# Optimization experiments

Hardware: AMD Instinct MI355X
Metric: run time of the kernel (lower is better)

The kernel has to match this reference:

```python
import math
import jax
import jax.numpy as jnp
from jax import lax

D_MODEL = 1024
BATCH = 1
SEQ = 16384
DEPTH = 4
DEC_BATCH = 8
DEC_SEQ = 64
PAST_LEN = 2048

CHUNK = 64
N_MIXERS = 2
N_GDN_LAYERS = (DEPTH + 1) // 2
N_SB_LAYERS = DEPTH // 2
MEM_TOKENS = 256
MEM_HEADS = 4
MEM_HEAD_DIM = 64
MEM_WIDTH = MEM_HEADS * MEM_HEAD_DIM
GDN_HEAD_DIM = 128
GDN_HEADS = 6
GDN_WIDTH = GDN_HEADS * GDN_HEAD_DIM
GDN_CONV = 4
GDN_CONV_CH = 3 * GDN_WIDTH
GDN_TOK_IN = 4 * GDN_WIDTH + 2 * GDN_HEADS
GDN_IN = GDN_TOK_IN + MEM_WIDTH
GDN_MIX = GDN_WIDTH + MEM_WIDTH
SB_HEAD_DIM = 128
SB_HEADS = 4
SB_WIDTH = SB_HEADS * SB_HEAD_DIM
SB_TOK_IN = 3 * SB_WIDTH
SB_IN = SB_TOK_IN + MEM_WIDTH
SB_MIX = SB_WIDTH + MEM_WIDTH
SB_BLOCK = 128
D_FF = 4 * D_MODEL
NORM_EPS = 1e-6


def rms_norm(x, gain):
    xf = x.astype(jnp.float32)
    y = xf * lax.rsqrt(jnp.mean(xf * xf, axis=-1, keepdims=True) + NORM_EPS)
    return (y * gain.astype(jnp.float32)).astype(x.dtype)


def l2_norm(x):
    xf = x.astype(jnp.float32)
    return (xf * lax.rsqrt(jnp.sum(xf * xf, axis=-1, keepdims=True) + NORM_EPS)).astype(x.dtype)


def causal_conv_silu(x, buf, w):
    t = x.shape[1]
    xp = jnp.concatenate([buf.astype(x.dtype), x], axis=1)
    y = xp[:, 0:t] * w[0]
    for j in range(1, GDN_CONV):
        y = y + xp[:, j:j + t] * w[j]
    return jax.nn.silu(y), xp[:, -(GDN_CONV - 1):]


def gdn_chunked(q, k, v, beta, g, s0, chunk):
    f32 = jnp.float32
    b, t, h, dk = q.shape
    dv = v.shape[-1]
    n = t // chunk

    def blocks(a):
        a = a.astype(f32).reshape((b, n, chunk, h) + a.shape[3:])
        return jnp.swapaxes(jnp.moveaxis(a, 2, 3), 0, 1)

    qc, kc, vc = blocks(q), blocks(k), blocks(v)
    bc = blocks(beta)
    gc = jnp.cumsum(blocks(g), axis=-1)
    idx = jnp.arange(chunk)
    causal = idx[:, None] >= idx[None, :]
    strict = idx[:, None] > idx[None, :]
    diff = gc[..., :, None] - gc[..., None, :]
    decay = jnp.where(causal, jnp.exp(jnp.where(causal, diff, 0.0)), 0.0)
    kb = kc * bc[..., None]
    lower = jnp.einsum('nbhid,nbhjd->nbhij', kb, kc) * jnp.where(strict, decay, 0.0)
    lhs = lower + jnp.eye(chunk, dtype=f32)
    rhs = jnp.concatenate([vc * bc[..., None], kb * jnp.exp(gc)[..., None]], axis=-1)
    sol = lax.linalg.triangular_solve(lhs, rhs, left_side=True, lower=True, unit_diagonal=True)
    u, w = sol[..., :dv], sol[..., dv:]
    a_intra = jnp.einsum('nbhid,nbhjd->nbhij', qc, kc) * decay
    q_dec = qc * jnp.exp(gc)[..., None]
    k_dec = kc * jnp.exp(gc[..., -1:] - gc)[..., None]
    g_last = jnp.exp(gc[..., -1])[..., None, None]

    def step(s, inp):
        u_c, w_c, a_c, qd_c, kd_c, gl_c = inp
        v_new = u_c - jnp.einsum('bhck,bhkv->bhcv', w_c, s)
        o_c = jnp.einsum('bhck,bhkv->bhcv', qd_c, s) + jnp.einsum('bhij,bhjv->bhiv', a_c, v_new)
        s = s * gl_c + jnp.einsum('bhck,bhcv->bhkv', kd_c, v_new)
        return s, o_c

    s_fin, o = lax.scan(step, s0.astype(f32), (u, w, a_intra, q_dec, k_dec, g_last))
    o = jnp.moveaxis(jnp.swapaxes(o, 0, 1), 2, 3).reshape(b, t, h, dv)
    return o, s_fin


def gdn_mixer(tok, conv_buf, s0, conv_w, a_log, dt_bias, o_gain):
    b, t, _ = tok.shape
    tw = GDN_WIDTH
    qkv_raw = tok[..., :3 * tw]
    z = tok[..., 3 * tw:4 * tw]
    b_raw = tok[..., 4 * tw:4 * tw + GDN_HEADS]
    a_raw = tok[..., 4 * tw + GDN_HEADS:]
    qkv, new_buf = causal_conv_silu(qkv_raw, conv_buf, conv_w)
    q, k, v = (u.reshape(b, t, GDN_HEADS, GDN_HEAD_DIM) for u in jnp.split(qkv, 3, axis=-1))
    q = l2_norm(q) * (GDN_HEAD_DIM ** -0.5)
    k = l2_norm(k)
    beta = jax.nn.sigmoid(b_raw.astype(jnp.float32))
    g = -jnp.exp(a_log.astype(jnp.float32)) * jax.nn.softplus(a_raw.astype(jnp.float32) + dt_bias.astype(jnp.float32))
    o, s_new = gdn_chunked(q, k, v, beta, g, s0, min(CHUNK, t))
    o = rms_norm(o.astype(tok.dtype), o_gain) * jax.nn.silu(z.reshape(b, t, GDN_HEADS, GDN_HEAD_DIM))
    return o.reshape(b, t, tw), new_buf, s_new.astype(tok.dtype)


def sb_qkv(tok, q_gain, k_gain):
    b, t, _ = tok.shape
    q, k, v = (u.reshape(b, t, SB_HEADS, SB_HEAD_DIM) for u in jnp.split(tok, 3, axis=-1))
    return rms_norm(q, q_gain) * (SB_HEAD_DIM ** -0.5), rms_norm(k, k_gain), v


def sb_attend(q, k_dg, v_dg, k_off, v_off):
    f32 = jnp.float32
    qn = q.shape[1]
    idx = jnp.arange(qn)
    strict = idx[:, None] > idx[None, :]
    incl = (idx[:, None] >= idx[None, :]).astype(f32)
    z_d = jnp.einsum('bqhd,bshd->bhqs', q, k_dg).astype(f32)
    m_d = jnp.where(strict, jnp.log1p(jnp.exp(z_d)), 0.0)
    c_d = jnp.einsum('bhqj,js->bhqs', m_d, incl)
    a_d = jnp.where(strict, jnp.exp(z_d - c_d), 0.0)
    out = jnp.einsum('bhqs,bshd->bqhd', a_d.astype(v_dg.dtype), v_dg)
    if k_off is not None:
        nb = k_off.shape[1]
        bi = jnp.arange(SB_BLOCK)
        incl_b = (bi[:, None] >= bi[None, :]).astype(f32)
        ni = jnp.arange(nb)
        later = (ni[:, None] > ni[None, :]).astype(f32)
        z_o = jnp.einsum('bqhd,bnshd->bhqns', q, k_off).astype(f32)
        m_o = jnp.log1p(jnp.exp(z_o))
        c_o = jnp.einsum('bhqnj,js->bhqns', m_o, incl_b)
        suf = jnp.einsum('bhqm,mn->bhqn', c_o[..., 0], later) + c_d[..., 0:1]
        a_o = jnp.exp(z_o - c_o - suf[..., None])
        out = out + jnp.einsum('bhqns,bnshd->bqhd', a_o.astype(v_off.dtype), v_off)
    return out


def sb_prompt(q, k, v):
    b, t, h, d = q.shape
    nb = t // SB_BLOCK
    outs = []
    for i in range(nb):
        lo, hi = i * SB_BLOCK, (i + 1) * SB_BLOCK
        if i == 0:
            k_off, v_off = None, None
        else:
            k_off = k[:, :lo].reshape(b, i, SB_BLOCK, h, d)
            v_off = v[:, :lo].reshape(b, i, SB_BLOCK, h, d)
        outs.append(sb_attend(q[:, lo:hi], k[:, lo:hi], v[:, lo:hi], k_off, v_off))
    return jnp.concatenate(outs, axis=1).reshape(b, t, h * d)


def memory_kv(mem, norm_g, w_kv, k_gain):
    b, m, _ = mem.shape
    kv = rms_norm(mem, norm_g) @ w_kv
    k, v = jnp.split(kv, 2, axis=-1)
    k = rms_norm(k.reshape(b, m, MEM_HEADS, MEM_HEAD_DIM), k_gain)
    return k, v.reshape(b, m, MEM_HEADS, MEM_HEAD_DIM)


def memory_attend(mq, mk, mv, q_gain):
    b, t, _ = mq.shape
    q = rms_norm(mq.reshape(b, t, MEM_HEADS, MEM_HEAD_DIM), q_gain)
    s = jnp.einsum('bthd,bmhd->bhtm', q, mk.astype(q.dtype)).astype(jnp.float32) * (MEM_HEAD_DIM ** -0.5)
    p = jax.nn.softmax(s, axis=-1).astype(q.dtype)
    return jnp.einsum('bhtm,bmhd->bthd', p, mv.astype(q.dtype)).reshape(b, t, MEM_WIDTH)


def sq_relu_mlp(h, w_up, w_down):
    a = jax.nn.relu(h @ w_up)
    return (a * a) @ w_down


def setup_inputs(seed: int = 0) -> dict:
    key = jax.random.key(seed)
    ks = jax.random.split(key, 27)
    f32 = jnp.float32
    nrm = lambda k, shape, s=1.0: s * jax.random.normal(k, shape, f32)
    gain = lambda k, shape: 1.0 + 0.02 * jax.random.normal(k, shape, f32)
    dt = jnp.exp(jax.random.uniform(ks[19], (N_GDN_LAYERS, GDN_HEADS), f32) * (math.log(0.1) - math.log(0.001)) + math.log(0.001))
    return {
        'x_prompt': nrm(ks[0], (BATCH, SEQ, D_MODEL)),
        'x_sample': nrm(ks[1], (DEC_BATCH, DEC_SEQ, D_MODEL)),
        'state_gdn_conv': nrm(ks[2], (N_GDN_LAYERS, DEC_BATCH, GDN_CONV - 1, GDN_CONV_CH)),
        'state_gdn_s': nrm(ks[3], (N_GDN_LAYERS, DEC_BATCH, GDN_HEADS, GDN_HEAD_DIM, GDN_HEAD_DIM), 0.1),
        'cache_sb_k': nrm(ks[4], (N_SB_LAYERS, DEC_BATCH, PAST_LEN, SB_HEADS, SB_HEAD_DIM)),
        'cache_sb_v': nrm(ks[5], (N_SB_LAYERS, DEC_BATCH, PAST_LEN, SB_HEADS, SB_HEAD_DIM)),
        'cache_mem_k': nrm(ks[6], (DEPTH, DEC_BATCH, MEM_TOKENS, MEM_HEADS, MEM_HEAD_DIM)),
        'cache_mem_v': nrm(ks[7], (DEPTH, DEC_BATCH, MEM_TOKENS, MEM_HEADS, MEM_HEAD_DIM)),
        'mem_prompt': nrm(ks[8], (BATCH, MEM_TOKENS, D_MODEL)),
        'norm_mix': gain(ks[9], (DEPTH, D_MODEL)),
        'norm_mem': gain(ks[10], (DEPTH, D_MODEL)),
        'norm_ffn': gain(ks[11], (DEPTH, D_MODEL)),
        'w_in_gdn': nrm(ks[12], (N_GDN_LAYERS, D_MODEL, GDN_IN), D_MODEL ** -0.5),
        'w_in_sb': nrm(ks[13], (N_SB_LAYERS, D_MODEL, SB_IN), D_MODEL ** -0.5),
        'w_mem_kv': nrm(ks[14], (DEPTH, D_MODEL, 2 * MEM_WIDTH), D_MODEL ** -0.5),
        'mem_q_gain': gain(ks[15], (DEPTH, MEM_HEAD_DIM)),
        'mem_k_gain': gain(ks[16], (DEPTH, MEM_HEAD_DIM)),
        'gdn_conv_w': nrm(ks[17], (N_GDN_LAYERS, GDN_CONV, GDN_CONV_CH), GDN_CONV ** -0.5),
        'gdn_a_log': jnp.log(jax.random.uniform(ks[18], (N_GDN_LAYERS, GDN_HEADS), f32, 1.0, 16.0)),
        'gdn_dt_bias': dt + jnp.log(-jnp.expm1(-dt)),
        'gdn_o_gain': gain(ks[20], (N_GDN_LAYERS, GDN_HEAD_DIM)),
        'sb_q_gain': gain(ks[21], (N_SB_LAYERS, SB_HEAD_DIM)),
        'sb_k_gain': gain(ks[22], (N_SB_LAYERS, SB_HEAD_DIM)),
        'w_out_gdn': nrm(ks[23], (N_GDN_LAYERS, GDN_MIX, D_MODEL), GDN_MIX ** -0.5),
        'w_out_sb': nrm(ks[26], (N_SB_LAYERS, SB_MIX, D_MODEL), SB_MIX ** -0.5),
        'w_up': nrm(ks[24], (DEPTH, D_MODEL, D_FF), D_MODEL ** -0.5),
        'w_down': nrm(ks[25], (DEPTH, D_FF, D_MODEL), D_FF ** -0.5),
    }


def reference(x_prompt, x_sample, state_gdn_conv, state_gdn_s, cache_sb_k, cache_sb_v, cache_mem_k, cache_mem_v,
              mem_prompt, norm_mix, norm_mem, norm_ffn, w_in_gdn, w_in_sb, w_mem_kv, mem_q_gain, mem_k_gain,
              gdn_conv_w, gdn_a_log, gdn_dt_bias, gdn_o_gain, sb_q_gain, sb_k_gain, w_out_gdn, w_out_sb, w_up, w_down):
    yp, ys = x_prompt, x_sample
    bp = x_prompt.shape[0]
    bs, t_new = x_sample.shape[0], x_sample.shape[1]
    past = cache_sb_k.shape[2]
    n_past_blk = past // SB_BLOCK
    pc, pst, pk, pv, pmk, pmv = [], [], [], [], [], []
    sc, sst, sk, sv = [], [], [], []
    for i in range(DEPTH):
        j = i // N_MIXERS
        mk, mv = memory_kv(mem_prompt, norm_mem[i], w_mem_kv[i], mem_k_gain[i])
        pmk.append(mk)
        pmv.append(mv)
# ... rest of the reference not shown
```

## Files before the change

kernel.hip:

```cpp
#include <hip/hip_runtime.h>
#include <hip/hip_cooperative_groups.h>
#include <cstdio>
#include <cstdint>
namespace cg = cooperative_groups;

typedef unsigned short bf16_t;
typedef short bf16x8 __attribute__((ext_vector_type(8)));
typedef float f32x16 __attribute__((ext_vector_type(16)));
typedef float f32x4 __attribute__((ext_vector_type(4)));
typedef unsigned u4 __attribute__((ext_vector_type(4)));
typedef unsigned u2 __attribute__((ext_vector_type(2)));
#define DEVI __device__ __forceinline__
__device__ __forceinline__ u4 mk4(unsigned a, unsigned b, unsigned c, unsigned d) { u4 r; r.x = a; r.y = b; r.z = c; r.w = d; return r; }
__device__ __forceinline__ u2 mk2(unsigned a, unsigned b) { u2 r; r.x = a; r.y = b; return r; }
#define MFMA32(a, b, c) __builtin_amdgcn_mfma_f32_32x32x16_bf16((a), (b), (c), 0, 0, 0)
#define LDS_BARRIER() do { asm volatile("s_waitcnt lgkmcnt(0)" ::: "memory"); __builtin_amdgcn_s_barrier(); } while (0)
#define GLOAD16(dst, ptr) asm volatile("global_load_dwordx4 %0, %1, off" : "=&v"(dst) : "v"(ptr) : "memory")
#define VMWAIT(n) asm volatile("s_waitcnt vmcnt(" #n ")" ::: "memory")
#define MFMA16(a, b, c) __builtin_amdgcn_mfma_f32_16x16x32_bf16((a), (b), (c), 0, 0, 0)

constexpr int DM = 1024, TP = 16384, TS = 512, TA = TP + TS, DFF = 4096;
constexpr int NP_GDN = 3456, NP_SB = 1792, MQ_GDN = 3200, MQ_SB = 1536;
constexpr int NCHUNK = 264, NITEM = NCHUNK * 6;
constexpr float EPS = 1e-6f;
// ... 164 lines not shown
  }
  base += tot;
}

DEVI void norm_row(const float* __restrict__ src, const float* __restrict__ gain, bf16_t* __restrict__ dst, int lane) {
  float4 v[4]; float ss = 0.f;
#pragma unroll
  for (int i = 0; i < 4; ++i) { v[i] = *(const float4*)(src + lane * 4 + 256 * i); ss += v[i].x * v[i].x + v[i].y * v[i].y + v[i].z * v[i].z + v[i].w * v[i].w; }
  ss = wave_sum(ss);
  const float sc = rsqrtf(ss * (1.f / 1024.f) + EPS);
#pragma unroll
  for (int i = 0; i < 4; ++i) {
    const float4 g = *(const float4*)(gain + lane * 4 + 256 * i);
    u2 o; o.x = pk2(v[i].x * sc * g.x, v[i].y * sc * g.y); o.y = pk2(v[i].z * sc * g.z, v[i].w * sc * g.w);
    *(u2*)(dst + lane * 4 + 256 * i) = o;
  }
}

DEVI void norm_row2(const float* __restrict__ s0, const float* __restrict__ s1, const float* __restrict__ gain, bf16_t* __restrict__ d0, bf16_t* __restrict__ d1, int lane) {
  float4 v[4], w[4]; float ss = 0.f, tt = 0.f;
#pragma unroll
  for (int i = 0; i < 4; ++i) { v[i] = *(const float4*)(s0 + lane * 4 + 256 * i); w[i] = *(const float4*)(s1 + lane * 4 + 256 * i); }
#pragma unroll
  for (int i = 0; i < 4; ++i) { ss += v[i].x * v[i].x + v[i].y * v[i].y + v[i].z * v[i].z + v[i].w * v[i].w; tt += w[i].x * w[i].x + w[i].y * w[i].y + w[i].z * w[i].z + w[i].w * w[i].w; }
#pragma unroll
  for (int o = 32; o >= 1; o >>= 1) { ss += __shfl_xor(ss, o); tt += __shfl_xor(tt, o); }
  const float sc = rsqrtf(ss * (1.f / 1024.f) + EPS), tc = rsqrtf(tt * (1.f / 1024.f) + EPS);
#pragma unroll
  for (int i = 0; i < 4; ++i) {
    const float4 g = *(const float4*)(gain + lane * 4 + 256 * i);
    u2 o; o.x = pk2(v[i].x * sc * g.x, v[i].y * sc * g.y); o.y = pk2(v[i].z * sc * g.z, v[i].w * sc * g.w);
    *(u2*)(d0 + lane * 4 + 256 * i) = o;
    u2 q; q.x = pk2(w[i].x * tc * g.x, w[i].y * tc * g.y); q.y = pk2(w[i].z * tc * g.z, w[i].w * tc * g.w);
    *(u2*)(d1 + lane * 4 + 256 * i) = q;
  }
}
DEVI void norm_all(const float* __restrict__ Y, const float* __restrict__ gain, bf16_t* __restrict__ XN, int gw, int ngw, int lane) {
  for (int r = gw; r < TA; r += ngw) norm_row(Y + (size_t)r * DM, gain, XN + (size_t)r * DM, lane);
}

struct KVSrc { const void* k; const void* v; int kpitch, vpitch, f32; };
template <int D>
DEVI void attn_load(const KVSrc& s, int r0, u4 (&kr)[D / 32], u4 (&vr)[D / 32]) {
  const int tid = get_tid();
#pragma unroll
  for (int i = 0; i < D / 32; ++i) {
    const int c = tid + 256 * i, key = c / (D / 8), dch = c % (D / 8);
    if (s.f32) {
      const float* kp = (const float*)s.k + (size_t)(r0 + key) * s.kpitch + dch * 8;
      const float* vp = (const float*)s.v + (size_t)(r0 + key) * s.vpitch + dch * 8;
      const float4 a = *(const float4*)kp, b = *(const float4*)(kp + 4), c2 = *(const float4*)vp, d2 = *(const float4*)(vp + 4);
      kr[i] = mk4(pk2(a.x, a.y), pk2(a.z, a.w), pk2(b.x, b.y), pk2(b.z, b.w));
      vr[i] = mk4(pk2(c2.x, c2.y), pk2(c2.z, c2.w), pk2(d2.x, d2.y), pk2(d2.z, d2.w));
    } else {
      kr[i] = *(const u4*)((const bf16_t*)s.k + (size_t)(r0 + key) * s.kpitch + dch * 8);
      vr[i] = *(const u4*)((const bf16_t*)s.v + (size_t)(r0 + key) * s.vpitch + dch * 8);
    }
  }
}
template <int D>
DEVI void attn_store(bf16_t* Ks, bf16_t* Vt, const u4 (&kr)[D / 32], const u4 (&vr)[D / 32]) {
  const int tid = get_tid();
#pragma unroll
  for (int i = 0; i < D / 32; ++i) {
    const int c = tid + 256 * i, key = c / (D / 8), dch = c % (D / 8);
    *(u4*)(Ks + key * (D + 8) + dch * 8) = kr[i];
    const int kx = key ^ ((dch & 15) << 2);
    const unsigned w[4] = {vr[i].x, vr[i].y, vr[i].z, vr[i].w};
#pragma unroll
    for (int e = 0; e < 8; ++e) Vt[(dch * 8 + e) * 72 + kx] = (bf16_t)((w[e >> 1] >> (16 * (e & 1))) & 0xffffu);
  }
}

template <int D, int MODE>
DEVI void attn_item(const bf16_t* __restrict__ qsrc, int qpitch, int nq, const float* __restrict__ qgain, float qscale,
                    const KVSrc& segA, int nA, int qposA0, int maskA, const KVSrc& segB, int nB,
                    bf16_t* __restrict__ out, int opitch, unsigned char* smem) {
  constexpr int KPT = D + 8, NKS = D / 16, NDB = D / 32, NCH = D / 32;
  constexpr int STAGE = 64 * KPT + D * 72;
  const int tid = get_tid(), lane = tid & 63, wave = tid >> 6, l31 = lane & 31, lh = lane >> 5;
  bf16_t* sbase = (bf16_t*)smem;
  const bool active = wave * 32 < nq;
  bf16x8 qf[NKS];
  {
    float qv[NKS][8]; float ss = 0.f;
    const bf16_t* qp = qsrc + (size_t)(wave * 32 + l31) * qpitch + lh * 8;
#pragma unroll
    for (int ks = 0; ks < NKS; ++ks) {
      u4 u = mk4(0, 0, 0, 0);
      if (active) u = *(const u4*)(qp + ks * 16);
      const unsigned w[4] = {u.x, u.y, u.z, u.w};
#pragma unroll
      for (int e = 0; e < 4; ++e) { qv[ks][2 * e] = lo2f(w[e]); qv[ks][2 * e + 1] = hi2f(w[e]); }
#pragma unroll
      for (int e = 0; e < 8; ++e) ss += qv[ks][e] * qv[ks][e];
    }
    ss += __shfl_xor(ss, 32);
    const float sc = rsqrtf(ss * (1.f / D) + EPS) * qscale;
#pragma unroll
    for (int ks = 0; ks < NKS; ++ks) {
      const float4 g0 = *(const float4*)(qgain + ks * 16 + lh * 8), g1 = *(const float4*)(qgain + ks * 16 + lh * 8 + 4);
      u4 u;
      u.x = pk2(qv[ks][0] * sc * g0.x, qv[ks][1] * sc * g0.y); u.y = pk2(qv[ks][2] * sc * g0.z, qv[ks][3] * sc * g0.w);
      u.z = pk2(qv[ks][4] * sc * g1.x, qv[ks][5] * sc * g1.y); u.w = pk2(qv[ks][6] * sc * g1.z, qv[ks][7] * sc * g1.w);
      qf[ks] = as_frag(u);
    }
  }
  f32x16 oacc[NDB];
#pragma unroll
  for (int db = 0; db < NDB; ++db)
#pragma unroll
    for (int r = 0; r < 16; ++r) oacc[db][r] = 0.f;
  float carry = 0.f, mx = -1e30f, lsum = 0.f;
  const int ntot = nA + nB;
  const int qpos = qposA0 + wave * 32 + l31;
  u4 kr[NCH], vr[NCH];
  {
    const bool inA = 0 < nA; const int tix = inA ? nA - 1 : nB - 1;
    attn_load<D>(inA ? segA : segB, tix * 64, kr, vr);
    __syncthreads();
    attn_store<D>(sbase, sbase + 64 * KPT, kr, vr);
    __syncthreads();
  }
  for (int it = 0; it < ntot; ++it) {
    const int cur = it & 1;
    if (it + 1 < ntot) {
      const bool nInA = (it + 1) < nA; const int tix = nInA ? nA - 2 - it : nB - 1 - (it + 1 - nA);
      attn_load<D>(nInA ? segA : segB, tix * 64, kr, vr);
    }
    const bool inA = it < nA;
// ... 50 lines not shown
          f32x16 zt;
#pragma unroll
          for (int r = 0; r < 16; ++r) zt[r] = 0.f;
#pragma unroll
          for (int ks = 0; ks < NKS; ++ks) {
            const bf16x8 a = *(const bf16x8*)(Ks + (rt * 32 + l31) * KPT + ks * 16 + lh * 8);
            zt = MFMA32(a, qf[ks], zt);
          }
          z[rt] = zt;
        }
        float tm = z[0][0];
#pragma unroll
        for (int rt = 0; rt < 2; ++rt)
#pragma unroll
          for (int i = 0; i < 16; ++i) tm = fmaxf(tm, z[rt][i]);
        tm = fmaxf(tm, __shfl_xor(tm, 32));
        const float nm = fmaxf(mx, tm);
        const float alpha = ex2(mx - nm);
        mx = nm;
        float ps = 0.f;
        float a_[2][16];
#pragma unroll
        for (int rt = 0; rt < 2; ++rt)
#pragma unroll
          for (int i = 0; i < 16; ++i) { a_[rt][i] = ex2(z[rt][i] - nm); ps += a_[rt][i]; }
        lsum = lsum * alpha + ps;
#pragma unroll
        for (int db = 0; db < NDB; ++db)
#pragma unroll
          for (int r = 0; r < 16; ++r) oacc[db][r] *= alpha;
#pragma unroll
        for (int rt = 0; rt < 2; ++rt)
#pragma unroll
          for (int s2 = 0; s2 < 2; ++s2)
            pf[rt][s2] = as_frag(mk4(pk2(a_[rt][8 * s2 + 0], a_[rt][8 * s2 + 1]), pk2(a_[rt][8 * s2 + 2], a_[rt][8 * s2 + 3]), pk2(a_[rt][8 * s2 + 4], a_[rt][8 * s2 + 5]), pk2(a_[rt][8 * s2 + 6], a_[rt][8 * s2 + 7])));
      }
#pragma unroll
      for (int db = 0; db < NDB; ++db) {
        const int d = db * 32 + l31, sw = ((d >> 3) & 15) << 2;
#pragma unroll
        for (int rt = 0; rt < 2; ++rt)
#pragma unroll
          for (int s = 0; s < 2; ++s) {
            const int kb0 = rt * 32 + 16 * s + 4 * lh;
            const u2 lo = *(const u2*)(Vt + d * 72 + (kb0 ^ sw));
            const u2 hi = *(const u2*)(Vt + d * 72 + ((kb0 + 8) ^ sw));
            oacc[db] = MFMA32(as_frag(mk4(lo.x, lo.y, hi.x, hi.y)), pf[rt][s], oacc[db]);
          }
      }
    }
    if (it + 1 < ntot) { bf16_t* nK = sbase + (cur ^ 1) * STAGE; attn_store<D>(nK, nK + 64 * KPT, kr, vr); }
    LDS_BARRIER();
  }
  if (active) {
    float inv = 1.f;
    if (MODE == 1) { const float l = lsum + __shfl_xor(lsum, 32); inv = 1.f / l; }
    bf16_t* op = out + (size_t)(wave * 32 + l31) * opitch + lh * 4;
#pragma unroll
    for (int db = 0; db < NDB; ++db)
#pragma unroll
      for (int g = 0; g < 4; ++g) {
        u2 o; o.x = pk2(oacc[db][g * 4] * inv, oacc[db][g * 4 + 1] * inv); o.y = pk2(oacc[db][g * 4 + 2] * inv, oacc[db][g * 4 + 3] * inv);
        *(u2*)(op + db * 32 + g * 8) = o;
      }
  }
}

DEVI void mem_attn_item(const KP& p, int layer, int item, const bf16_t* P, int np, int mqoff, bf16_t* mix, int mixp, int mixoff, unsigned char* smem) {
  const int h = item & 3;
  int t0, nq; const float *kk, *vv;
  if (item < 512) { t0 = (item >> 2) * 128; nq = 128; kk = p.out + O_PMK + (size_t)layer * 65536; vv = p.out + O_PMV + (size_t)layer * 65536; }
  else { const int b = (item - 512) >> 2; t0 = TP + b * 64; nq = 64; kk = p.in[6] + ((size_t)layer * 8 + b) * 65536; vv = p.in[7] + ((size_t)layer * 8 + b) * 65536; }
  KVSrc s; s.k = kk + h * 64; s.v = vv + h * 64; s.kpitch = 256; s.vpitch = 256; s.f32 = 1;
  attn_item<64, 1>(P + (size_t)t0 * np + mqoff + h * 64, np, nq, p.in[15] + layer * 64, 0.125f * LOG2E, s, 4, 0, 0, s, 0,
                   mix + (size_t)t0 * mixp + mixoff + h * 64, mixp, smem);
}

DEVI void gdn_prep_item(const KP& p, int j, int ci, int h, const bf16_t* P, unsigned char* smem) {
  constexpr int NP = NP_GDN;
  const int tid = get_tid(), lane = tid & 63, wave = tid >> 6;
  const int item = ci * 6 + h;
  const bool samp = ci >= 256;
  const int b = ci - 256;
  const int t0 = samp ? TP + b * 64 : ci * 64;
  float* stage = (float*)smem;
  float* sL = (float*)smem;
  bf16_t* qn = (bf16_t*)(smem + 33280);
  bf16_t* kn = qn + 64 * 136;
  float* sgc = (float*)(smem + 33280 + 2 * 64 * 136 * 2);
  float* sbeta = sgc + 64;
  float* segc = sbeta + 64;
  unsigned char* gi = p.ws + WS_G + (size_t)item * G_ITEM;
  bf16_t* gU = (bf16_t*)gi; bf16_t* gW = gU + 8192; bf16_t* gQD = gW + 8192; bf16_t* gKDT = gQD + 8192; bf16_t* gAI = gKDT + 8192;
  const float* convw = p.in[17] + (size_t)j * 4 * 2304;
  const float* cstate = p.in[2] + ((size_t)j * 8 + (samp ? b : 0)) * 3 * 2304;
  const bf16_t* Pc = P + (size_t)t0 * NP;
  __syncthreads();
  if (wave == 0) {
    const float braw = bf2f(Pc[(size_t)lane * NP + 3072 + h]), araw = bf2f(Pc[(size_t)lane * NP + 3078 + h]);
    const float beta = 1.f / (1.f + expf(-braw));
    const float xx = araw + p.in[19][j * 6 + h];
    const float sp = xx > 20.f ? xx : log1pf(expf(xx));
    float g = -expf(p.in[18][j * 6 + h]) * sp;
#pragma unroll
    for (int d = 1; d < 64; d <<= 1) { const float v = __shfl_up(g, d); if (lane >= d) g += v; }
    sgc[lane] = g; sbeta[lane] = beta; segc[lane] = expf(g);
    if (lane == 63) ((float*)(p.ws + WS_GL))[item] = expf(g);
  }
  if (samp || ci == 255) {
    float* dst = samp ? p.out + O_SGC + ((size_t)j * 8 + b) * 3 * 2304 : p.out + O_PGC + (size_t)j * 3 * 2304;
    for (int idx = tid; idx < 1152; idx += 256) {
      const int r = idx / 384, cc = idx % 384, ch = (cc >> 7) * 768 + h * 128 + (cc & 127);
      dst[r * 2304 + ch] = bf2f(Pc[(size_t)(61 + r) * NP + ch]);
    }
  }
  const float gcl_dummy = 0.f; (void)gcl_dummy;
#pragma unroll 1
  for (int which = 0; which < 2; ++which) {
    {
      const int c = tid & 127, th = tid >> 7, ch = which * 768 + h * 128 + c;
      const float w0 = convw[ch], w1 = convw[2304 + ch], w2 = convw[2 * 2304 + ch], w3 = convw[3 * 2304 + ch];
      float xm3, xm2, xm1;
      if (th == 1) { xm3 = bf2f(Pc[(size_t)29 * NP + ch]); xm2 = bf2f(Pc[(size_t)30 * NP + ch]); xm1 = bf2f(Pc[(size_t)31 * NP + ch]); }
      else if (samp) { xm3 = cstate[ch]; xm2 = cstate[2304 + ch]; xm1 = cstate[2 * 2304 + ch]; }
      else if (ci == 0) { xm3 = xm2 = xm1 = 0.f; }
      else { xm3 = bf2f(Pc[-(ptrdiff_t)3 * NP + ch]); xm2 = bf2f(Pc[-(ptrdiff_t)2 * NP + ch]); xm1 = bf2f(Pc[-(ptrdiff_t)NP + ch]); }
      const bf16_t* pp = Pc + (size_t)(th * 32) * NP + ch;
#pragma unroll 8
      for (int tt = 0; tt < 32; ++tt) {
        const float x0 = bf2f(pp[(size_t)tt * NP]);
        const float y = w0 * xm3 + w1 * xm2 + w2 * xm1 + w3 * x0;
        stage[(th * 32 + tt) * 129 + c] = silu(y);
        xm3 = xm2; xm2 = xm1; xm1 = x0;
      }
    }
    __syncthreads();
    {
      const int tt = tid >> 2, part = tid & 3;
      float v[32]; float ss = 0.f;
#pragma unroll
      for (int e = 0; e < 32; ++e) { v[e] = stage[tt * 129 + part * 32 + e]; ss += v[e] * v[e]; }
      ss += __shfl_xor(ss, 1); ss += __shfl_xor(ss, 2);
      float rinv = rsqrtf(ss + EPS);
      if (which == 0) rinv *= 0.08838834764831845f;
      bf16_t* dn = (which == 0 ? qn : kn) + tt * 136 + part * 32;
      const float eg = segc[tt];
#pragma unroll
      for (int e = 0; e < 32; e += 8) {
        u4 u; u.x = pk2(v[e] * rinv, v[e + 1] * rinv); u.y = pk2(v[e + 2] * rinv, v[e + 3] * rinv); u.z = pk2(v[e + 4] * rinv, v[e + 5] * rinv); u.w = pk2(v[e + 6] * rinv, v[e + 7] * rinv);
        *(u4*)(dn + e) = u;
        if (which == 0) {
          const float s2 = rinv * eg;
          u4 w; w.x = pk2(v[e] * s2, v[e + 1] * s2); w.y = pk2(v[e + 2] * s2, v[e + 3] * s2); w.z = pk2(v[e + 4] * s2, v[e + 5] * s2); w.w = pk2(v[e + 6] * s2, v[e + 7] * s2);
          *(u4*)(gQD + tt * 128 + part * 32 + e) = w;
        }
      }
    }
    __syncthreads();
  }
  {
    const int d = tid & 127, th = tid >> 7;
    const float gcl = sgc[63];
#pragma unroll
    for (int q8 = 0; q8 < 4; ++q8) {
      float f[8];
#pragma unroll
      for (int e = 0; e < 8; ++e) { const int tt = th * 32 + q8 * 8 + e; f[e] = bf2f(kn[tt * 136 + d]) * expf(gcl - sgc[tt]); }
      *(u4*)(gKDT + d * 64 + th * 32 + q8 * 8) = mk4(pk2(f[0], f[1]), pk2(f[2], f[3]), pk2(f[4], f[5]), pk2(f[6], f[7]));
    }
  }
  {
    const int l31 = lane & 31, lh = lane >> 5, ri = wave >> 1, cj = wave & 1;
    f32x16 kk, qk;
#pragma unroll
    for (int r = 0; r < 16; ++r) { kk[r] = 0.f; qk[r] = 0.f; }
#pragma unroll
    for (int ks = 0; ks < 8; ++ks) {
      const bf16x8 ak = *(const bf16x8*)(kn + (ri * 32 + l31) * 136 + ks * 16 + lh * 8);
      const bf16x8 aq = *(const bf16x8*)(qn + (ri * 32 + l31) * 136 + ks * 16 + lh * 8);
      const bf16x8 bk = *(const bf16x8*)(kn + (cj * 32 + l31) * 136 + ks * 16 + lh * 8);
      kk = MFMA32(ak, bk, kk); qk = MFMA32(aq, bk, qk);
    }
    const int jj = cj * 32 + l31; const float gj = sgc[jj];
#pragma unroll
    for (int r = 0; r < 16; ++r) {
      const int ii = ri * 32 + (r >> 2) * 8 + lh * 4 + (r & 3);
      const float dec = ii >= jj ? expf(sgc[ii] - gj) : 0.f;
      sL[ii * 64 + jj] = ii > jj ? sbeta[ii] * kk[r] * dec : 0.f;
      gAI[ii * 64 + jj] = f2bf(qk[r] * dec);
    }
  }
  __syncthreads();
  {
    float x[64];
    if (tid < 128) {
      const int ch = 1536 + h * 128 + tid;
      const float w0 = convw[ch], w1 = convw[2304 + ch], w2 = convw[2 * 2304 + ch], w3 = convw[3 * 2304 + ch];
      float xm3, xm2, xm1;
      if (samp) { xm3 = cstate[ch]; xm2 = cstate[2304 + ch]; xm1 = cstate[2 * 2304 + ch]; }
      else if (ci == 0) { xm3 = xm2 = xm1 = 0.f; }
      else { xm3 = bf2f(Pc[-(ptrdiff_t)3 * NP + ch]); xm2 = bf2f(Pc[-(ptrdiff_t)2 * NP + ch]); xm1 = bf2f(Pc[-(ptrdiff_t)NP + ch]); }
#pragma unroll
      for (int tt = 0; tt < 64; ++tt) {
        const float x0 = bf2f(Pc[(size_t)tt * NP + ch]);
        const float y = w0 * xm3 + w1 * xm2 + w2 * xm1 + w3 * x0;
        x[tt] = silu(y) * sbeta[tt];
        xm3 = xm2; xm2 = xm1; xm1 = x0;
        if ((tt & 7) == 7) __builtin_amdgcn_sched_barrier(0);
      }
    } else {
#pragma unroll
      for (int tt = 0; tt < 64; ++tt) { x[tt] = bf2f(kn[tt * 136 + tid - 128]) * sbeta[tt] * segc[tt]; if ((tt & 7) == 7) __builtin_amdgcn_sched_barrier(0); }
    }
#pragma unroll
    for (int i = 1; i < 64; ++i) {
      float a = x[i];
#pragma unroll
      for (int jx = 0; jx < i; ++jx) a -= sL[i * 64 + jx] * x[jx];
      x[i] = a;
      __builtin_amdgcn_sched_barrier(0);
    }
    bf16_t* dst = (tid < 128 ? gU : gW) + (tid & 127);
#pragma unroll
    for (int tt = 0; tt < 64; ++tt) { dst[tt * 128] = f2bf(x[tt]); if ((tt & 7) == 7) __builtin_amdgcn_sched_barrier(0); }
  }
}

struct ScanFrags { u4 w[4], qd[4], ai[2], kdt[2][2]; unsigned u[4]; float gl; };
DEVI void scan_load(const KP& p, int item, int wave, int lane, int sl, ScanFrags& f) {
  const int n = lane & 15, g = lane >> 4;
  const unsigned char* gi = p.ws + WS_G + (size_t)item * G_ITEM;
  const bf16_t* gU = (const bf16_t*)gi; const bf16_t* gW = gU + 8192; const bf16_t* gQD = gW + 8192; const bf16_t* gKDT = gQD + 8192; const bf16_t* gAI = gKDT + 8192;
#pragma unroll
  for (int s = 0; s < 4; ++s) { GLOAD16(f.w[s], gW + (16 * wave + n) * 128 + 32 * s + 8 * g); GLOAD16(f.qd[s], gQD + (16 * wave + n) * 128 + 32 * s + 8 * g); }
#pragma unroll
  for (int s = 0; s < 2; ++s) {
    GLOAD16(f.ai[s], gAI + (16 * wave + n) * 64 + 32 * s + 8 * g);
#pragma unroll
    for (int tt = 0; tt < 2; ++tt) GLOAD16(f.kdt[tt][s], gKDT + (32 * wave + 16 * tt + n) * 64 + 32 * s + 8 * g);
  }
// ... 102 lines not shown
    for (;;) {
      unsigned sum = 0; nx = 0; mine = 0;
      for (unsigned j = 0; j < 16; ++j) { const unsigned c = ld_relaxed(ctr + 544 + 8 * j); sum += c; nx += c ? 1u : 0u; mine = (j == x) ? c : mine; }
      if (sum == nb) break;
      __builtin_amdgcn_s_sleep(2);
    }
    sb[0] = x; sb[1] = mine; sb[2] = nx;
  }
  __syncthreads();
}
DEVI void gbar(unsigned* ctr, unsigned* sb, unsigned& gen) {
  asm volatile("s_waitcnt vmcnt(0)" ::: "memory");
  __syncthreads();
  gen++;
  if (get_tid() == 0) {
    const unsigned x = sb[0], nloc = sb[1], nx = sb[2];
    const unsigned old = __hip_atomic_fetch_add(ctr + 704 + 8 * x, 1u, __ATOMIC_RELAXED, __HIP_MEMORY_SCOPE_AGENT);
    if (old + 1u == gen * nloc) {
      __builtin_amdgcn_fence(__ATOMIC_RELEASE, "agent");
      asm volatile("s_waitcnt vmcnt(0)" ::: "memory");
      __hip_atomic_fetch_add(ctr + 528, 1u, __ATOMIC_RELAXED, __HIP_MEMORY_SCOPE_AGENT);
    }
    while (ld_relaxed(ctr + 528) < gen * nx) __builtin_amdgcn_s_sleep(2);
    __builtin_amdgcn_fence(__ATOMIC_ACQUIRE, "agent");
    asm volatile("s_waitcnt vmcnt(0)" ::: "memory");
  }
  __syncthreads();
}
#ifndef ONLY
#define ENAB(k) true
#else
#define ENAB(k) ((ONLY) == (k))
#endif
__global__ void __launch_bounds__(256, 2) mk_fwd(KP p) {
  __shared__ __attribute__((aligned(16))) unsigned char smem[73728];
  cg::grid_group grid = cg::this_grid();
  const int bid = blockIdx.x, nb = gridDim.x;
  const int ngw = nb * 4;
  unsigned char* ws = p.ws;
  unsigned* ctr = (unsigned*)(ws + WS_CTR);
  float* Y = p.out + O_YP;
  bf16_t* XN = (bf16_t*)(ws + WS_XN);
  bf16_t* MIX = (bf16_t*)(ws + WS_MIX);
  bf16_t* Pb = (bf16_t*)(ws + WS_P);
  bf16_t* Hb = (bf16_t*)(ws + WS_H);
  bool did = false;
  unsigned bgen = 0;
  __shared__ unsigned s_bar[4];
  gbar_setup(ctr, nb, s_bar);
  grid.sync();
  for (int ph = p.ph_lo; ph < p.ph_hi; ++ph) {
    const int layer = ph == 0 ? 0 : (ph - 1) / 9, sub = ph == 0 ? -1 : (ph - 1) % 9;
    const int kind = layer & 1, j = layer >> 1;
    if (sub == 3 && kind == 1) continue;
    if (sub == 8 && layer == 3) continue;
    if (did) gbar(ctr, s_bar, bgen);
    did = true;
    const int tid = get_tid(), lane = tid & 63, wave = tid >> 6, gw = bid * 4 + wave;
    (void)tid;
    const int np = kind ? NP_SB : NP_GDN, mqoff = kind ? MQ_SB : MQ_GDN, mixp = kind ? 768 : 1024, mixoff = kind ? 512 : 768;
    if (ph == 0 && ENAB(0)) {
      int base = 0;
      convert_group(base, bid, nb, p.in[12], (bf16_t*)(ws + WS_WIG), 2, 1024, 3340, 3456, 3084, 116, smem);
      convert_group(base, bid, nb, p.in[13], (bf16_t*)(ws + WS_WIS), 2, 1024, 1792, 1792, 1 << 30, 0, smem);
      convert_group(base, bid, nb, p.in[14], (bf16_t*)(ws + WS_WKV), 4, 1024, 512, 512, 1 << 30, 0, smem);
      convert_group(base, bid, nb, p.in[23], (bf16_t*)(ws + WS_WOG), 2, 1024, 1024, 1024, 1 << 30, 0, smem);
      convert_group(base, bid, nb, p.in[24], (bf16_t*)(ws + WS_WOS), 2, 768, 1024, 1024, 1 << 30, 0, smem);
      convert_group(base, bid, nb, p.in[25], (bf16_t*)(ws + WS_WUP), 4, 1024, 4096, 4096, 1 << 30, 0, smem);
      convert_group(base, bid, nb, p.in[26], (bf16_t*)(ws + WS_WDN), 4, 4096, 1024, 1024, 1 << 30, 0, smem);
      for (int r = gw; r < TA; r += ngw) norm_row(r < TP ? p.in[0] + (size_t)r * DM : p.in[1] + (size_t)(r - TP) * DM, p.in[9], XN + (size_t)r * DM, lane);
      for (int i = bid * 256 + tid; i < TS * DM / 4; i += nb * 256) ((float4*)(Y + (size_t)TP * DM))[i] = ((const float4*)p.in[1])[i];
      for (int r = gw; r < 1024; r += ngw) norm_row(p.in[8] + (size_t)(r & 255) * DM, p.in[10] + (r >> 8) * DM, (bf16_t*)(ws + WS_MEMN) + (size_t)r * DM, lane);
    } else if (sub == 0 && ENAB(1)) {
      EpiArgs ea{}; ea.cb = Pb; ea.ldc = np;
      const bf16_t* wt = kind ? (const bf16_t*)(ws + WS_WIS) + (size_t)j * 1792 * 1024 : (const bf16_t*)(ws + WS_WIG) + (size_t)j * 3456 * 1024;
      gemm_phase<0>(XN, DM, wt, 1024, TA, np, ea, smem);
      if (layer == 0) {
        for (int t = bid; t < 32; t += nb) {
          const int l = t >> 3, r = t & 7;
          EpiArgs e2{}; e2.cf = (float*)(ws + WS_MEMKV) + (size_t)l * 256 * 512; e2.ldc = 512;
          gemm_tile<3>((const bf16_t*)(ws + WS_MEMN) + (size_t)l * 256 * DM, DM, (const bf16_t*)(ws + WS_WKV) + (size_t)l * 512 * DM, DM, 1024, (r >> 2) << 7, (r & 3) << 7, e2, smem);
        }
      }
    } else if (sub == 1 && ENAB(2)) {
      if (layer == 0) {
        const float* kv = (const float*)(ws + WS_MEMKV);
        for (int it = gw; it < 4096; it += ngw) {
          const int l = it >> 10, m = (it >> 2) & 255, hh = it & 3;
          const float kx = kv[((size_t)l * 256 + m) * 512 + hh * 64 + lane], vx = kv[((size_t)l * 256 + m) * 512 + 256 + hh * 64 + lane];
          const float ss = wave_sum(kx * kx);
          p.out[O_PMK + ((size_t)l * 256 + m) * 256 + hh * 64 + lane] = kx * rsqrtf(ss * (1.f / 64.f) + EPS) * p.in[16][l * 64 + lane];
          p.out[O_PMV + ((size_t)l * 256 + m) * 256 + hh * 64 + lane] = vx;
        }
      }
      if (kind == 0) {
        for (int it = bid; it < NITEM; it += nb) gdn_prep_item(p, j, it / 6, it % 6, Pb, smem);
      } else {
        bf16_t* Kb = (bf16_t*)(ws + WS_G);
        const float* kg = p.in[22] + j * 128;
        for (int t = gw; t < TA; t += ngw) {
          const bf16_t* pr = Pb + (size_t)t * np;
          const u4 ku = *(const u4*)(pr + 512 + lane * 8), vu = *(const u4*)(pr + 1024 + lane * 8);
          float kf[8] = {lo2f(ku.x), hi2f(ku.x), lo2f(ku.y), hi2f(ku.y), lo2f(ku.z), hi2f(ku.z), lo2f(ku.w), hi2f(ku.w)};
          float ss = 0.f;
#pragma unroll
          for (int e = 0; e < 8; ++e) ss += kf[e] * kf[e];
          ss += __shfl_xor(ss, 1); ss += __shfl_xor(ss, 2); ss += __shfl_xor(ss, 4); ss += __shfl_xor(ss, 8);
          const float sc = rsqrtf(ss * (1.f / 128.f) + EPS);
          const int c0 = (lane & 15) * 8;
#pragma unroll
          for (int e = 0; e < 8; ++e) kf[e] *= sc * kg[c0 + e];
          float* ok = t < TP ? p.out + O_PSK + ((size_t)j * TP + t) * 512 : p.out + O_SSK + ((size_t)j * TS + (t - TP)) * 512;
          float* ov = t < TP ? p.out + O_PSV + ((size_t)j * TP + t) * 512 : p.out + O_SSV + ((size_t)j * TS + (t - TP)) * 512;
          *(float4*)(ok + lane * 8) = make_float4(kf[0], kf[1], kf[2], kf[3]); *(float4*)(ok + lane * 8 + 4) = make_float4(kf[4], kf[5], kf[6], kf[7]);
          *(float4*)(ov + lane * 8) = make_float4(lo2f(vu.x), hi2f(vu.x), lo2f(vu.y), hi2f(vu.y)); *(float4*)(ov + lane * 8 + 4) = make_float4(lo2f(vu.z), hi2f(vu.z), lo2f(vu.w), hi2f(vu.w));
          *(u4*)(Kb + (size_t)t * 512 + lane * 8) = mk4(pk2(kf[0], kf[1]), pk2(kf[2], kf[3]), pk2(kf[4], kf[5]), pk2(kf[6], kf[7]));
        }
      }
    } else if (sub == 2 && ENAB(3)) {
      unsigned* c = ctr + layer * 4;
      if (kind == 0) {
        bf16_t* O = XN;
        if (bid < 64 && (bid & 7) < 6) {
          const int h = bid & 7, sl = bid >> 3;
          gdn_scan_stream(p, j, 0, 256, h, sl, nullptr, p.out + O_PGS + ((size_t)j * 6 + h) * 16384, O, smem);
        }
        for (;;) {
          const int it = next_item(c);
          if (it >= 384 + 544) break;
          if (it < 384) { const int b = it / 48, r = it % 48, h = r >> 3, sl = r & 7;
            gdn_scan_stream(p, j, 256 + b, 1, h, sl, p.in[3] + (((size_t)j * 8 + b) * 6 + h) * 16384, p.out + O_SGS + (((size_t)j * 8 + b) * 6 + h) * 16384, O, smem);
          } else mem_attn_item(p, layer, it - 384, Pb, np, mqoff, MIX, mixp, mixoff, smem);
        }
      } else {
        const bf16_t* Kb = (const bf16_t*)(ws + WS_G);
        const float qs = 0.08838834764831845f * LOG2E;
        for (;;) {
          const int it = next_item(c);
          if (it >= 512 + 32 + 544) break;
          if (it < 512) {
            const int qb = 127 - (it >> 2), h = it & 3;
            KVSrc s; s.k = Kb + h * 128; s.v = Pb + 1024 + h * 128; s.kpitch = 512; s.vpitch = np; s.f32 = 0;
            attn_item<128, 0>(Pb + (size_t)(qb * 128) * np + h * 128, np, 128, p.in[21] + j * 128, qs, s, 2 * qb + 2, qb * 128, 1, s, 0,
                              MIX + (size_t)(qb * 128) * mixp + h * 128, mixp, smem);
          } else if (it < 544) {
            const int b = (it - 512) >> 2, h = it & 3, t0 = TP + b * 64;
            KVSrc sa; sa.k = Kb + (size_t)t0 * 512 + h * 128; sa.v = Pb + (size_t)t0 * np + 1024 + h * 128; sa.kpitch = 512; sa.vpitch = np; sa.f32 = 0;
            KVSrc sb; sb.k = p.in[4] + ((size_t)j * 8 + b) * 2048 * 512 + h * 128; sb.v = p.in[5] + ((size_t)j * 8 + b) * 2048 * 512 + h * 128; sb.kpitch = 512; sb.vpitch = 512; sb.f32 = 1;
            attn_item<128, 0>(Pb + (size_t)t0 * np + h * 128, np, 64, p.in[21] + j * 128, qs, sa, 1, 0, 1, sb, 32,
                              MIX + (size_t)t0 * mixp + h * 128, mixp, smem);
          } else mem_attn_item(p, layer, it - 544, Pb, np, mqoff, MIX, mixp, mixoff, smem);
        }
      }
    } else if (sub == 3 && ENAB(4)) {
      const bf16_t* O = XN;
      const float* og = p.in[20] + j * 128;
      for (int it = gw; it < TA * 6; it += ngw) {
        const int t = it / 6, h = it % 6;
        const unsigned ou = *(const unsigned*)(O + (size_t)t * 768 + h * 128 + lane * 2);
        const unsigned zu = *(const unsigned*)(Pb + (size_t)t * np + 2304 + h * 128 + lane * 2);
        const float o0 = lo2f(ou), o1 = hi2f(ou), z0 = lo2f(zu), z1 = hi2f(zu);
        const float ss = wave_sum(o0 * o0 + o1 * o1);
        const float sc = rsqrtf(ss * (1.f / 128.f) + EPS);
        *(unsigned*)(MIX + (size_t)t * 1024 + h * 128 + lane * 2) = pk2(o0 * sc * og[lane * 2] * silu(z0), o1 * sc * og[lane * 2 + 1] * silu(z1));
      }
    } else if (sub == 4 && ENAB(5)) {
      EpiArgs ea{}; ea.yout = Y;
      if (layer == 0) { ea.res0 = p.in[0]; ea.res1 = p.in[1]; } else { ea.res0 = Y; ea.res1 = nullptr; }
      const bf16_t* wt = kind ? (const bf16_t*)(ws + WS_WOS) + (size_t)j * 1024 * 768 : (const bf16_t*)(ws + WS_WOG) + (size_t)j * 1024 * 1024;
      gemm_phase_res(MIX, mixp, wt, mixp, ea, smem);
    } else if (sub == 5) {
      norm_all(Y, p.in[11] + layer * DM, XN, gw, ngw, lane);
    } else if (sub == 6 && ENAB(6)) {
      EpiArgs ea{}; ea.cb = Hb; ea.ldc = DFF;
      gemm_phase<2>(XN, DM, (const bf16_t*)(ws + WS_WUP) + (size_t)layer * 4096 * 1024, 1024, TA, 4096, ea, smem);
    } else if (sub == 7 && ENAB(7)) {
      EpiArgs ea{}; ea.yout = Y; ea.res0 = Y; ea.res1 = nullptr;
      gemm_phase_res(Hb, DFF, (const bf16_t*)(ws + WS_WDN) + (size_t)layer * 1024 * 4096, 4096, ea, smem);
    } else if (sub == 8) {
      norm_all(Y, p.in[9] + (layer + 1) * DM, XN, gw, ngw, lane);
    }
  }
}

extern "C" void kernel_launch(void* const* d_in, const int* in_sizes, int n_in, void* d_out, int out_size, void* d_ws, size_t ws_size, hipStream_t stream) {
  static int grid_blocks = 0;
  if (!grid_blocks) {
    int dev = 0, cus = 0, per_cu = 0;
    (void)hipGetDevice(&dev);
    (void)hipDeviceGetAttribute(&cus, hipDeviceAttributeMultiprocessorCount, dev);
    (void)hipOccupancyMaxActiveBlocksPerMultiprocessor(&per_cu, mk_fwd, 256, 0);
    if (per_cu > 2) per_cu = 2;
    if (per_cu < 1) per_cu = 1;
    grid_blocks = cus * per_cu;
    if (ws_size < WS_END) fprintf(stderr, "kernel_launch: workspace too small: %zu < %zu\n", ws_size, (size_t)WS_END);
  }
  (void)hipMemsetAsync((char*)d_ws + WS_CTR, 0, 4096, stream);
  KP p{};
  for (int i = 0; i < 27; ++i) p.in[i] = (const float*)d_in[i];
  p.out = (float*)d_out; p.ws = (unsigned char*)d_ws; p.ph_lo = 0; p.ph_hi = 37;
  void* args[] = {&p};
  hipError_t e = hipLaunchCooperativeKernel((void*)mk_fwd, dim3(grid_blocks), dim3(256), args, 0, stream);
  if (e != hipSuccess) fprintf(stderr, "cooperative launch failed: %s (grid %d)\n", hipGetErrorString(e), grid_blocks);
}
```

Before: 6.565 ms.

## Split long-context stick-breaking attention blocks into near/far halves and combine via carry

For the second half of the prompt query blocks, the causal stick-breaking attention is split into a near part (the recent keys, masked, which also records the per-row log-stick carry) and a far part (older keys, unmasked, written to a scratch buffer). A new combine phase in the previously skipped sub-step adds the far output scaled by exp2(-carry) into the mixer output. The aim is to balance work items, since late query blocks otherwise dominate the tail of the phase. It also switches the GDN decay and gate math to fast __expf/__logf intrinsics and adds a scheduling barrier in the fp32 KV load path. The split costs an extra grid barrier phase, extra scratch traffic, and bf16 rounding of the partial outputs.

```diff
diff --git a/kernel.hip b/kernel.hip
--- a/kernel.hip
+++ b/kernel.hip
@@ -240,6 +240,7 @@
       const float4 a = *(const float4*)kp, b = *(const float4*)(kp + 4), c2 = *(const float4*)vp, d2 = *(const float4*)(vp + 4);
       kr[i] = mk4(pk2(a.x, a.y), pk2(a.z, a.w), pk2(b.x, b.y), pk2(b.z, b.w));
       vr[i] = mk4(pk2(c2.x, c2.y), pk2(c2.z, c2.w), pk2(d2.x, d2.y), pk2(d2.z, d2.w));
+      __builtin_amdgcn_sched_barrier(0);
     } else {
       kr[i] = *(const u4*)((const bf16_t*)s.k + (size_t)(r0 + key) * s.kpitch + dch * 8);
       vr[i] = *(const u4*)((const bf16_t*)s.v + (size_t)(r0 + key) * s.vpitch + dch * 8);
@@ -263,7 +264,7 @@
 template <int D, int MODE>
 DEVI void attn_item(const bf16_t* __restrict__ qsrc, int qpitch, int nq, const float* __restrict__ qgain, float qscale,
                     const KVSrc& segA, int nA, int qposA0, int maskA, const KVSrc& segB, int nB,
-                    bf16_t* __restrict__ out, int opitch, unsigned char* smem) {
+                    bf16_t* __restrict__ out, int opitch, unsigned char* smem, float* __restrict__ carry_out = nullptr) {
   constexpr int KPT = D + 8, NKS = D / 16, NDB = D / 32, NCH = D / 32;
   constexpr int STAGE = 64 * KPT + D * 72;
   const int tid = get_tid(), lane = tid & 63, wave = tid >> 6, l31 = lane & 31, lh = lane >> 5;
@@ -420,6 +421,7 @@
     if (it + 1 < ntot) { bf16_t* nK = sbase + (cur ^ 1) * STAGE; attn_store<D>(nK, nK + 64 * KPT, kr, vr); }
     LDS_BARRIER();
   }
+  if (active && carry_out && lh == 0) carry_out[(size_t)(wave * 32 + l31) * 4] = carry;
   if (active) {
     float inv = 1.f;
     if (MODE == 1) { const float l = lsum + __shfl_xor(lsum, 32); inv = 1.f / l; }
@@ -466,14 +468,14 @@
   __syncthreads();
   if (wave == 0) {
     const float braw = bf2f(Pc[(size_t)lane * NP + 3072 + h]), araw = bf2f(Pc[(size_t)lane * NP + 3078 + h]);
-    const float beta = 1.f / (1.f + expf(-braw));
+    const float beta = 1.f / (1.f + __expf(-braw));
     const float xx = araw + p.in[19][j * 6 + h];
-    const float sp = xx > 20.f ? xx : log1pf(expf(xx));
-    float g = -expf(p.in[18][j * 6 + h]) * sp;
+    const float sp = xx > 20.f ? xx : __logf(1.f + __expf(xx));
+    float g = -__expf(p.in[18][j * 6 + h]) * sp;
 #pragma unroll
     for (int d = 1; d < 64; d <<= 1) { const float v = __shfl_up(g, d); if (lane >= d) g += v; }
-    sgc[lane] = g; sbeta[lane] = beta; segc[lane] = expf(g);
-    if (lane == 63) ((float*)(p.ws + WS_GL))[item] = expf(g);
+    sgc[lane] = g; sbeta[lane] = beta; segc[lane] = __expf(g);
+    if (lane == 63) ((float*)(p.ws + WS_GL))[item] = __expf(g);
   }
   if (samp || ci == 255) {
     float* dst = samp ? p.out + O_SGC + ((size_t)j * 8 + b) * 3 * 2304 : p.out + O_PGC + (size_t)j * 3 * 2304;
@@ -533,7 +535,7 @@
     for (int q8 = 0; q8 < 4; ++q8) {
       float f[8];
 #pragma unroll
-      for (int e = 0; e < 8; ++e) { const int tt = th * 32 + q8 * 8 + e; f[e] = bf2f(kn[tt * 136 + d]) * expf(gcl - sgc[tt]); }
+      for (int e = 0; e < 8; ++e) { const int tt = th * 32 + q8 * 8 + e; f[e] = bf2f(kn[tt * 136 + d]) * __expf(gcl - sgc[tt]); }
       *(u4*)(gKDT + d * 64 + th * 32 + q8 * 8) = mk4(pk2(f[0], f[1]), pk2(f[2], f[3]), pk2(f[4], f[5]), pk2(f[6], f[7]));
     }
   }
@@ -553,7 +555,7 @@
 #pragma unroll
     for (int r = 0; r < 16; ++r) {
       const int ii = ri * 32 + (r >> 2) * 8 + lh * 4 + (r & 3);
-      const float dec = ii >= jj ? expf(sgc[ii] - gj) : 0.f;
+      const float dec = ii >= jj ? __expf(sgc[ii] - gj) : 0.f;
       sL[ii * 64 + jj] = ii > jj ? sbeta[ii] * kk[r] * dec : 0.f;
       gAI[ii * 64 + jj] = f2bf(qk[r] * dec);
     }
@@ -762,7 +764,6 @@
   for (int ph = p.ph_lo; ph < p.ph_hi; ++ph) {
     const int layer = ph == 0 ? 0 : (ph - 1) / 9, sub = ph == 0 ? -1 : (ph - 1) % 9;
     const int kind = layer & 1, j = layer >> 1;
-    if (sub == 3 && kind == 1) continue;
     if (sub == 8 && layer == 3) continue;
     if (did) gbar(ctr, s_bar, bgen);
     did = true;
@@ -844,23 +845,41 @@
         }
       } else {
         const bf16_t* Kb = (const bf16_t*)(ws + WS_G);
+        bf16_t* OFAR = (bf16_t*)(ws + WS_G + (32ull << 20));
+        float* CARRY = (float*)(ws + WS_G + (64ull << 20));
         const float qs = 0.08838834764831845f * LOG2E;
         for (;;) {
           const int it = next_item(c);
-          if (it >= 512 + 32 + 544) break;
-          if (it < 512) {
-            const int qb = 127 - (it >> 2), h = it & 3;
-            KVSrc s; s.k = Kb + h * 128; s.v = Pb + 1024 + h * 128; s.kpitch = 512; s.vpitch = np; s.f32 = 0;
-            attn_item<128, 0>(Pb + (size_t)(qb * 128) * np + h * 128, np, 128, p.in[21] + j * 128, qs, s, 2 * qb + 2, qb * 128, 1, s, 0,
-                              MIX + (size_t)(qb * 128) * mixp + h * 128, mixp, smem);
-          } else if (it < 544) {
-            const int b = (it - 512) >> 2, h = it & 3, t0 = TP + b * 64;
+          if (it >= 768 + 32 + 544) break;
+          if (it < 768) {
+            int qb, idx, whole;
+            if (it < 640) { const int pr = it / 20, r = it % 20; if (r < 8) { qb = 127 - 2 * pr; idx = r; whole = 0; } else if (r < 12) { qb = 63 - pr; idx = r - 8; whole = 1; } else { qb = 126 - 2 * pr; idx = r - 12; whole = 0; } }
+            else { qb = 31 - ((it - 640) >> 2); idx = (it - 640) & 3; whole = 1; }
+            const int h = whole ? idx : (idx >> 1), far = whole ? 0 : (idx & 1), near_ = (!whole && !far);
+            const int nAi = whole ? 2 * qb + 2 : qb + 1, koff = near_ ? (qb + 1) * 64 : 0;
+            KVSrc s; s.k = Kb + (size_t)koff * 512 + h * 128; s.v = Pb + (size_t)koff * np + 1024 + h * 128; s.kpitch = 512; s.vpitch = np; s.f32 = 0;
+            bf16_t* op = far ? OFAR + (size_t)(qb * 128) * 512 + h * 128 : MIX + (size_t)(qb * 128) * mixp + h * 128;
+            float* co = near_ ? CARRY + (size_t)(qb * 128) * 4 + h : nullptr;
+            attn_item<128, 0>(Pb + (size_t)(qb * 128) * np + h * 128, np, 128, p.in[21] + j * 128, qs, s, nAi, qb * 128 - koff, far ? 0 : 1, s, 0, op, far ? 512 : mixp, smem, co);
+          } else if (it < 800) {
+            const int b = (it - 768) >> 2, h = it & 3, t0 = TP + b * 64;
             KVSrc sa; sa.k = Kb + (size_t)t0 * 512 + h * 128; sa.v = Pb + (size_t)t0 * np + 1024 + h * 128; sa.kpitch = 512; sa.vpitch = np; sa.f32 = 0;
             KVSrc sb; sb.k = p.in[4] + ((size_t)j * 8 + b) * 2048 * 512 + h * 128; sb.v = p.in[5] + ((size_t)j * 8 + b) * 2048 * 512 + h * 128; sb.kpitch = 512; sb.vpitch = 512; sb.f32 = 1;
             attn_item<128, 0>(Pb + (size_t)t0 * np + h * 128, np, 64, p.in[21] + j * 128, qs, sa, 1, 0, 1, sb, 32,
                               MIX + (size_t)t0 * mixp + h * 128, mixp, smem);
-          } else mem_attn_item(p, layer, it - 544, Pb, np, mqoff, MIX, mixp, mixoff, smem);
+          } else mem_attn_item(p, layer, it - 800, Pb, np, mqoff, MIX, mixp, mixoff, smem);
         }
+      }
+    } else if (sub == 3 && kind == 1) {
+      const bf16_t* OFAR = (const bf16_t*)(ws + WS_G + (32ull << 20));
+      const float* CARRY = (const float*)(ws + WS_G + (64ull << 20));
+      for (int t = TP / 2 + gw; t < TP; t += ngw) {
+        const u4 a = *(const u4*)(MIX + (size_t)t * mixp + lane * 8), b = *(const u4*)(OFAR + (size_t)t * 512 + lane * 8);
+        const float sc = ex2(-CARRY[(size_t)t * 4 + (lane >> 4)]);
+        u4 o;
+        o.x = pk2(lo2f(a.x) + sc * lo2f(b.x), hi2f(a.x) + sc * hi2f(b.x)); o.y = pk2(lo2f(a.y) + sc * lo2f(b.y), hi2f(a.y) + sc * hi2f(b.y));
+        o.z = pk2(lo2f(a.z) + sc * lo2f(b.z), hi2f(a.z) + sc * hi2f(b.z)); o.w = pk2(lo2f(a.w) + sc * lo2f(b.w), hi2f(a.w) + sc * hi2f(b.w));
+        *(u4*)(MIX + (size_t)t * mixp + lane * 8) = o;
       }
     } else if (sub == 3 && ENAB(4)) {
       const bf16_t* O = XN;
```

Result: faster. 5.895 ms (-10.2%).
